# Kernel optimization log

Measured on AMD Instinct MI355X. Metric: run time of the kernel, lower is better.

## Reference

```python
"""Hybrid bidirectional encoder trunk with parallel head groups (Hymba-style).

Two consecutive layers are applied, with the same parameter arrays, to two request groups:
  x_prompt (BATCH, SEQ, D_MODEL), c_prompt (BATCH, D_MODEL)      -> y_prompt (BATCH, SEQ, D_MODEL)
  x_sample (DEC_BATCH, DEC_SEQ, D_MODEL), c_sample (DEC_BATCH, D_MODEL) -> y_sample (DEC_BATCH, DEC_SEQ, D_MODEL)
Each layer: adaLN-modulated RMSNorm -> one combined input projection whose columns are
partitioned among four parallel mixers (bidirectional chunked GLA, FNet Fourier mixing,
GQA with QK-RMSNorm and 2-D axial rotary, chunked gMLP spatial gating) plus a SiLU gate
path -> concat -> one output projection -> post RMSNorm -> gated residual add.
"""
import jax, jax.numpy as jnp
from jax import lax
import numpy as np

D_MODEL = 1024
BATCH = 4
SEQ = 4096
DEPTH = 2
DEC_BATCH = 2
DEC_SEQ = 8192

GRID_W = 64
A_HEADS = 4
A_DK = 32
A_DV = 64
A_W = A_HEADS * A_DV
A_KW = A_HEADS * A_DK
GLA_RANK = 16
GLA_GATE_NORM = 16.0
GLA_CHUNK = 64
B_GROUPS = 4
B_GC = 64
B_W = B_GROUPS * B_GC
C_HEADS = 8
C_KV = 2
C_HD = 64
C_W = C_HEADS * C_HD
C_KVW = C_KV * C_HD
Q_BLOCK = 128
ROPE_AXIS_DIM = C_HD // 2
ROPE_THETA = 10000.0
D_GROUPS = 4
D_GC = 64
D_W = D_GROUPS * D_GC
SGU_CHUNK = 128
D_MIX = A_W + B_W + C_W + D_W
IN_SPLITS = (A_KW, A_KW, A_W, 2 * GLA_RANK, B_W, C_W, C_KVW, C_KVW, D_W, D_W, D_MIX)
D_IN = 2 * A_KW + A_W + 2 * GLA_RANK + B_W + C_W + 2 * C_KVW + 2 * D_W + D_MIX
EPS = 1e-6


def rms_norm(x, g):
    xf = x.astype(jnp.float32)
    y = xf * lax.rsqrt(jnp.mean(xf * xf, axis=-1, keepdims=True) + EPS)
    return (y * g.astype(jnp.float32)).astype(x.dtype)


def gla_chunked(q, k, v, g, strict):
    """Chunked gated linear attention over positions (one direction).
    q, k, g: (B, N, H, dk); v: (B, N, H, dv); g = log forget gates (<= 0).
    o_t = sum_{s<=t (s<t if strict)} (q_t * prod_{r=s+1..t} a_r) . k_s  v_s
    """
    bsz, n, h, dk = q.shape
    dv = v.shape[-1]
    nc = n // GLA_CHUNK

    def chunks(t):
        return t.astype(jnp.float32).reshape(bsz, nc, GLA_CHUNK, h, t.shape[-1]).transpose(1, 0, 3, 2, 4)

    qc, kc, vc, gc = chunks(q), chunks(k), chunks(v), chunks(g)
    mask = jnp.tril(jnp.ones((GLA_CHUNK, GLA_CHUNK), dtype=bool), k=-1 if strict else 0)

    def step(state, inp):
        qi, ki, vi, gi = inp
        b = jnp.cumsum(gi, axis=-2)
        inter = jnp.einsum('bhtd,bhdv->bhtv', qi * jnp.exp(b), state)
        diff = b[:, :, :, None, :] - b[:, :, None, :, :]
        decay = jnp.exp(jnp.where(mask[:, :, None], diff, -jnp.inf))
        scores = jnp.einsum('bhtd,bhsd,bhtsd->bhts', qi, ki, decay)
        intra = jnp.einsum('bhts,bhsv->bhtv', scores, vi)
        b_last = b[:, :, -1:, :]
        state = jnp.exp(b_last[:, :, 0, :])[..., None] * state + jnp.einsum(
            'bhsd,bhsv->bhdv', ki * jnp.exp(b_last - b), vi)
        return state, inter + intra

    state0 = jnp.zeros((bsz, h, dk, dv), jnp.float32)
    _, out = lax.scan(step, state0, (qc, kc, vc, gc))
    return out.transpose(1, 0, 3, 2, 4).reshape(bsz, n, h, dv)


def gla_branch(q, k, v, lr, wg2_f, bg_f, wg2_b, bg_b, onorm_g):
    bsz, n, _ = q.shape
    q = q.reshape(bsz, n, A_HEADS, A_DK) * (A_DK ** -0.5)
    k = k.reshape(bsz, n, A_HEADS, A_DK)
    v = v.reshape(bsz, n, A_HEADS, A_DV)
    lr_f, lr_b = jnp.split(lr, 2, axis=-1)

    def log_gate(lr_d, w2, b2):
        logits = (lr_d @ w2 + b2).astype(jnp.float32)
        return (jax.nn.log_sigmoid(logits) / GLA_GATE_NORM).reshape(bsz, n, A_HEADS, A_DK)

    o_f = gla_chunked(q, k, v, log_gate(lr_f, wg2_f, bg_f), strict=False)
    flip = lambda t: jnp.flip(t, axis=1)
    o_b = flip(gla_chunked(flip(q), flip(k), flip(v), flip(log_gate(lr_b, wg2_b, bg_b)), strict=True))
    o = rms_norm(o_f + o_b, onorm_g)
    return o.reshape(bsz, n, A_W).astype(v.dtype)


def fnet_branch(u, fnet_w):
    bsz, n, _ = u.shape
    uf = u.astype(jnp.float32).reshape(bsz, n, B_GROUPS, B_GC)
    mixed = jnp.real(jnp.fft.fft2(uf, axes=(1, 3), norm="ortho"))
    return mixed.reshape(bsz, n, B_W).astype(u.dtype) @ fnet_w


def axial_rope_angles(n_tokens):
    rows = n_tokens // GRID_W
    row = jnp.repeat(jnp.arange(rows, dtype=jnp.float32), GRID_W)
    col = jnp.tile(jnp.arange(GRID_W, dtype=jnp.float32), rows)
    freqs = ROPE_THETA ** (-jnp.arange(0, ROPE_AXIS_DIM, 2, dtype=jnp.float32) / ROPE_AXIS_DIM)
    ang = jnp.concatenate([row[:, None] * freqs, col[:, None] * freqs], axis=-1)
    return jnp.cos(ang), jnp.sin(ang)


def apply_rope(x, cos, sin):
    xf = x.astype(jnp.float32).reshape(*x.shape[:-1], C_HD // 2, 2)
    x0, x1 = xf[..., 0], xf[..., 1]
    c = cos[None, :, None, :]
    s = sin[None, :, None, :]
    out = jnp.stack([x0 * c - x1 * s, x0 * s + x1 * c], axis=-1).reshape(x.shape)
    return out.astype(x.dtype)


def attention_branch(q, k, v, qn_g, kn_g):
    bsz, n, _ = q.shape
    nb = n // Q_BLOCK
    grp = C_HEADS // C_KV
    q = rms_norm(q.reshape(bsz, n, C_HEADS, C_HD), qn_g)
    k = rms_norm(k.reshape(bsz, n, C_KV, C_HD), kn_g)
    v = v.reshape(bsz, n, C_KV, C_HD)
    cos, sin = axial_rope_angles(n)
    q = apply_rope(q, cos, sin)
    k = apply_rope(k, cos, sin)
    qb = q.reshape(bsz, nb, Q_BLOCK, C_KV, grp, C_HD).transpose(1, 0, 3, 4, 2, 5)
    kt = k.transpose(0, 2, 1, 3)
    vt = v.transpose(0, 2, 1, 3)
    scale = C_HD ** -0.5

    def attend_block(qblk):
        s = jnp.einsum('bkgqd,bksd->bkgqs', qblk, kt).astype(jnp.float32) * scale
        p = jax.nn.softmax(s, axis=-1)
        return jnp.einsum('bkgqs,bksd->bkgqd', p.astype(vt.dtype), vt)

    o = lax.map(attend_block, qb)
    return o.transpose(1, 0, 4, 2, 3, 5).reshape(bsz, n, C_W)


def sgu_branch(u, v, norm_g, w_s, b_s):
    bsz, n, _ = u.shape
    nch = n // SGU_CHUNK
    vn = rms_norm(v, norm_g).reshape(bsz, nch, SGU_CHUNK, D_GROUPS, D_GC)
    mixed = jnp.einsum('gts,bnsgc->bntgc', w_s, vn) + b_s.T[None, None, :, :, None]
    return u * mixed.reshape(bsz, n, D_W)


def hybrid_layer(x, c, ada_w, ada_b, pre_g, post_g, w_in, gla_wg2_f, gla_bg_f, gla_wg2_b, gla_bg_b,
                 gla_onorm_g, fnet_w, q_norm_g, k_norm_g, sgu_norm_g, sgu_w, sgu_b, w_out):
    shift, scale, gate = jnp.split(jax.nn.silu(c) @ ada_w + ada_b, 3, axis=-1)
    h = rms_norm(x, pre_g) * (1 + scale[:, None, :]) + shift[:, None, :]
    proj = h @ w_in
    splits = [int(i) for i in np.cumsum(IN_SPLITS)[:-1]]
    a_q, a_k, a_v, a_lr, b_u, c_q, c_k, c_v, d_u, d_v, z = jnp.split(proj, splits, axis=-1)
    out_a = gla_branch(a_q, a_k, a_v, a_lr, gla_wg2_f, gla_bg_f, gla_wg2_b, gla_bg_b, gla_onorm_g)
    out_b = fnet_branch(b_u, fnet_w)
    out_c = attention_branch(c_q, c_k, c_v, q_norm_g, k_norm_g)
    out_d = sgu_branch(d_u, d_v, sgu_norm_g, sgu_w, sgu_b)
    mixed = jnp.concatenate([out_a, out_b, out_c, out_d], axis=-1) * jax.nn.silu(z)
    y = rms_norm(mixed @ w_out, post_g)
    return x + gate[:, None, :] * y


def setup_inputs(seed: int = 0) -> dict:
    key = jax.random.key(seed)
    ks = jax.random.split(key, 21)
    f32 = jnp.float32
    nrm = lambda k, shape, s: jax.random.normal(k, shape, f32) * s
    return {
        "x_prompt": nrm(ks[0], (BATCH, SEQ, D_MODEL), 1.0),
        "x_sample": nrm(ks[1], (DEC_BATCH, DEC_SEQ, D_MODEL), 1.0),
        "c_prompt": nrm(ks[2], (BATCH, D_MODEL), 1.0),
        "c_sample": nrm(ks[3], (DEC_BATCH, D_MODEL), 1.0),
        "ada_w": nrm(ks[4], (DEPTH, D_MODEL, 3 * D_MODEL), 0.5 * D_MODEL ** -0.5),
        "ada_b": nrm(ks[5], (DEPTH, 3 * D_MODEL), 0.02),
        "norm_pre_g": 1.0 + nrm(ks[6], (DEPTH, D_MODEL), 0.02),
        "norm_post_g": 1.0 + nrm(ks[7], (DEPTH, D_MODEL), 0.02),
        "w_in": nrm(ks[8], (DEPTH, D_MODEL, D_IN), D_MODEL ** -0.5),
        "gla_wg2_f": nrm(ks[9], (DEPTH, GLA_RANK, A_KW), GLA_RANK ** -0.5),
        "gla_bg_f": nrm(ks[10], (DEPTH, A_KW), 0.1),
        "gla_wg2_b": nrm(ks[11], (DEPTH, GLA_RANK, A_KW), GLA_RANK ** -0.5),
        "gla_bg_b": nrm(ks[12], (DEPTH, A_KW), 0.1),
        "gla_onorm_g": 1.0 + nrm(ks[13], (DEPTH, A_DV), 0.02),
        "fnet_w": nrm(ks[14], (DEPTH, B_W, B_W), B_W ** -0.5),
        "q_norm_g": 1.0 + nrm(ks[15], (DEPTH, C_HD), 0.02),
        "k_norm_g": 1.0 + nrm(ks[16], (DEPTH, C_HD), 0.02),
        "sgu_norm_g": 1.0 + nrm(ks[17], (DEPTH, D_W), 0.02),
        "sgu_w": nrm(ks[18], (DEPTH, D_GROUPS, SGU_CHUNK, SGU_CHUNK), SGU_CHUNK ** -0.5),
        "sgu_b": 1.0 + nrm(ks[19], (DEPTH, D_GROUPS, SGU_CHUNK), 0.02),
        "w_out": nrm(ks[20], (DEPTH, D_MIX, D_MODEL), D_MIX ** -0.5),
    }


def reference(x_prompt, x_sample, c_prompt, c_sample, ada_w, ada_b, norm_pre_g, norm_post_g, w_in,
              gla_wg2_f, gla_bg_f, gla_wg2_b, gla_bg_b, gla_onorm_g, fnet_w, q_norm_g, k_norm_g,
              sgu_norm_g, sgu_w, sgu_b, w_out):
    y_prompt = x_prompt
    y_sample = x_sample
    for l in range(DEPTH):
        layer_params = (ada_w[l], ada_b[l], norm_pre_g[l], norm_post_g[l], w_in[l],
                        gla_wg2_f[l], gla_bg_f[l], gla_wg2_b[l], gla_bg_b[l], gla_onorm_g[l],
                        fnet_w[l], q_norm_g[l], k_norm_g[l], sgu_norm_g[l], sgu_w[l], sgu_b[l], w_out[l])
        y_prompt = hybrid_layer(y_prompt, c_prompt, *layer_params)
        y_sample = hybrid_layer(y_sample, c_sample, *layer_params)
    return (y_prompt, y_sample)
```

## Files before the change

### kernel.hip

```cpp
#include <hip/hip_runtime.h>
#include <hip/hip_cooperative_groups.h>
#include <cstdio>
#include <cstdint>
namespace cg = cooperative_groups;
__device__ __forceinline__ int otid() { int t = threadIdx.x; asm volatile("" : "+v"(t)); return t; }
namespace pg8 {
#define PG8_LAS __attribute__((address_space(3)))
typedef unsigned short bf16_t;
typedef short bf16x8 __attribute__((ext_vector_type(8)));
typedef float f32x4 __attribute__((ext_vector_type(4)));
typedef unsigned u32x4 __attribute__((ext_vector_type(4)));
constexpr int BM = 256, BK = 64, HALF = 128, HTB = HALF * BK * 2  , STAGE_BYTES = 8 * HTB, NXCD = 8, WGM = 8;

__host__ __device__ __forceinline__ int lds_byte(int r, int c) { const int st = (r >> 4) * 2 + (c >> 5), rr = r & 15, cc = c & 31, ob = rr * 64 + cc * 2; return st * 1024 + (ob ^ (((ob >> 9) & 1) << 5)); }
__host__ __device__ __forceinline__ void stage_rc(int b, int& R, int& C) { const int st = b / 1024, sb = b % 1024, swz = sb ^ (((sb >> 9) & 1) << 5); R = (st >> 1) * 16 + swz / 64; C = (st & 1) * 32 + (swz % 64) / 2; }
__host__ __device__ __forceinline__ int perm32(int rho) { const int n = rho >> 4, i = rho & 15; return 8 * (i >> 2) + 4 * n + (i & 3); }

struct Unit { int pm, pn; };
struct Gemm { const bf16_t* A; const bf16_t* Bt; int M, N, K, lda, ldb; };

struct StaticOrder {
    int nM, nN, nwg, G, c;
    __host__ __device__ void init(int M, int N, int G_, int c_) { nM = M / BM; nN = N / BM; nwg = nM * nN; G = G_; c = c_; }
    __host__ __device__ bool next(int i, Unit& u) const {
// ... 394 lines not shown
constexpr int LDS_BYTES = 147456;
constexpr float EPSN = 1e-6f;
constexpr float ATT_C2 = 0.125f * 1.4426950408889634f;

struct Params {
    const float *xp, *xs, *cp, *cs, *ada_w, *ada_b, *pre_g, *post_g, *w_in, *wg2f, *bgf, *wg2b, *bgb, *onorm_g, *fnet_w, *qn_g, *kn_g, *sgu_ng, *sgu_w, *sgu_b, *w_out;
    float* out; unsigned char* ws;
};
typedef const float* cfp;
struct Ctx { float* out; unsigned char* ws; LAS cfp* tab; };

DI float bf2f(u16 v) { return __uint_as_float((unsigned)v << 16); }
DI float bflo(unsigned w) { return __uint_as_float(w << 16); }
DI float bfhi(unsigned w) { return __uint_as_float(w & 0xffff0000u); }
DI unsigned f2bf(float f) { unsigned u = __float_as_uint(f); return (u + 0x7fffu + ((u >> 16) & 1u)) >> 16; }
DI unsigned pk2(float lo, float hi) { return f2bf(lo) | (f2bf(hi) << 16); }
DI float wave_sum(float v) {
#pragma unroll
    for (int o = 1; o < 64; o <<= 1) v += __shfl_xor(v, o);
    return v;
}
using pg8::silu_f;
DI float logsig(float x) { return fminf(x, 0.f) - log1pf(__expf(-fabsf(x))); }
DI void seq_info(int s, int& row0, int& N) { if (s < 4) { row0 = s * 4096; N = 4096; } else { row0 = 16384 + (s - 4) * 8192; N = 8192; } }
DI int row_seq(int r) { return r < 16384 ? (r >> 12) : 4 + ((r - 16384) >> 13); }
DI void unpack8(const v4u r, float (&f)[8]) { f[0] = bflo(r.x); f[1] = bfhi(r.x); f[2] = bflo(r.y); f[3] = bfhi(r.y); f[4] = bflo(r.z); f[5] = bfhi(r.z); f[6] = bflo(r.w); f[7] = bfhi(r.w); }
DI v4u pack8(const float (&f)[8]) { v4u r; r.x = pk2(f[0], f[1]); r.y = pk2(f[2], f[3]); r.z = pk2(f[4], f[5]); r.w = pk2(f[6], f[7]); return r; }
#define LDS_WAIT() asm volatile("s_waitcnt lgkmcnt(0)" ::: "memory")


typedef short bf16x8_t __attribute__((ext_vector_type(8)));
typedef float f32x4_t __attribute__((ext_vector_type(4)));
DI bf16x8_t ldfrag(const LAS u16* base, int pitch, int row0, int k0, int lane) { return *(const LAS bf16x8_t*)(base + (row0 + (lane & 15)) * pitch + k0 + 8 * (lane >> 4)); }
#define MFMA16(a, b, c) __builtin_amdgcn_mfma_f32_16x16x32_bf16((a), (b), (c), 0, 0, 0)
DI float wave_prefix(float g, int lane) {
#pragma unroll
    for (int o = 1; o < 64; o <<= 1) { const float t = __shfl_up(g, o); if (lane >= o) g += t; }
    return g; }
DI float wave_suffix(float g, int lane) {
#pragma unroll
    for (int o = 1; o < 64; o <<= 1) { const float t = __shfl_down(g, o); if (lane + o < 64) g += t; }
    return g; }
DI int win_src_col(int j) {
    if (j < 1280) return 2080 + j;
    if (j < 1792) return 800 + (j - 1280);
    if (j < 1920) return 1312 + (j - 1792);
    if (j < 2048) return 1440 + (j - 1920);
    const int q = j - 2048;
    if (q < 512) return q;
    if (q < 768) return -1;
    if (q < 1024) return 544 + (q - 768);
    if (q < 1280) return 1568 + (q - 1024);
    return 1824 + (q - 1280);
}
DI void transpose_item(const float* W, int ldw, int src_n0, int K, u16* WT, int dst_n0, int k0, LAS float* scr, int lane) {
    float tv[32];
#pragma unroll
    for (int i = 0; i < 32; ++i) tv[i] = W[(size_t)(k0 + 2 * i + (lane >> 5)) * ldw + src_n0 + (lane & 31)];
#pragma unroll
    for (int i = 0; i < 32; ++i) scr[(2 * i + (lane >> 5)) * 33 + (lane & 31)] = tv[i];
    LDS_WAIT();
    const int c = lane & 7;
#pragma unroll
    for (int j = 0; j < 4; ++j) { const int n = (lane >> 3) + 8 * j; const LAS float* s = scr + (8 * c) * 33 + n;
        v4u o; o.x = pk2(s[0 * 33], s[1 * 33]); o.y = pk2(s[2 * 33], s[3 * 33]); o.z = pk2(s[4 * 33], s[5 * 33]); o.w = pk2(s[6 * 33], s[7 * 33]);
        *(v4u*)(WT + (size_t)(dst_n0 + n) * K + k0 + 8 * c) = o; }
// ... 104 lines not shown
        for (int r = 0; r < 2; ++r) { const int row = rowb + r;
            const int s = row_seq(row); int row0, N; seq_info(s, row0, N); const int pos = row - row0;
            const float coord = (i < 16) ? (float)(pos >> 6) : (float)(pos & 63);
            float sn, cs; sincosf(coord * freq, &sn, &cs);
            unsigned* ptr = (unsigned*)(P1 + (size_t)row * P1P + P1_Q);
            const size_t cidx = ((size_t)row0 * 2 + (size_t)(lane >> 5) * N + pos) * 32 + i;
#pragma unroll
            for (int it = 0; it < 5; ++it) { const bool isq = it < 4;
                const unsigned w = wv[r][it]; const float x0 = bflo(w), x1 = bfhi(w);
                float ss = x0 * x0 + x1 * x1;
#pragma unroll
                for (int o = 1; o < 32; o <<= 1) ss += __shfl_xor(ss, o);
                const float rstd = 1.f / sqrtf(ss * (1.f / 64.f) + EPSN);
                const float y0 = x0 * rstd * (isq ? gq0 : gk0), y1 = x1 * rstd * (isq ? gq1 : gk1);
                float o0 = y0 * cs - y1 * sn, o1 = y0 * sn + y1 * cs;
                if (isq) { ptr[it * 64 + lane] = pk2(o0 * ATT_C2, o1 * ATT_C2); } else { KC[cidx] = pk2(o0, o1); } }
            VC[cidx] = wv[r][5]; }
    }
}
DI void gla_scan_cols(LAS float* Gf, LAS float* Gb, int lane) {
    LAS float* G = (lane >> 5) ? Gb : Gf; const int d = lane & 31; float v[64];
#pragma unroll
    for (int i = 0; i < 64; ++i) v[i] = G[i * 33 + d];
    if (lane >> 5) {
#pragma unroll
        for (int i = 62; i >= 0; --i) v[i] += v[i + 1];
    } else {
#pragma unroll
        for (int i = 1; i < 64; ++i) v[i] += v[i - 1];
    }
#pragma unroll
    for (int i = 0; i < 64; ++i) G[i * 33 + d] = v[i];
}
DI void gla_local_item(const Ctx& p, int l, int item, LAS float* F) {
    const int tid = otid(), lane = tid & 63, w = tid >> 6; const int gc = item >> 2, h = item & 3; const size_t rb = (size_t)gc * 64;
    const u16* P2 = (const u16*)(p.ws + WS_P2);
    LAS float* Gf = F; LAS float* Gb = Gf + 2112; LAS float* Kx = Gb + 2112; LAS u16* KDT = (LAS u16*)(Kx + 2112); LAS u16* VT = KDT + 2 * 32 * 72;
    { const int t2 = tid & 255, i = t2 >> 2, c = t2 & 3; const u16* r = P2 + (rb + i) * P2P + h * 32 + c * 8; float f[8];
        const int dirb = tid >> 8; const float* bias = p.tab[dirb ? 12 : 10] + l * 128 + h * 32 + c * 8; LAS float* G = dirb ? Gb : Gf;
        unpack8(*(const v4u*)(r + (dirb ? P2_GB : P2_GF)), f);
#pragma unroll
        for (int q = 0; q < 8; ++q) G[i * 33 + c * 8 + q] = logsig(f[q] + bias[q]) * (1.f / 16.f);
        if (!dirb) { unpack8(*(const v4u*)(r + P2_AK), f);
#pragma unroll
            for (int q = 0; q < 8; ++q) Kx[i * 33 + c * 8 + q] = f[q]; } }
    { const int i = tid >> 3, c = tid & 7; const v4u raw = *(const v4u*)(P2 + (rb + i) * P2P + P2_AV + h * 64 + c * 8);
        const unsigned ww[4] = {raw.x, raw.y, raw.z, raw.w};
#pragma unroll
        for (int q = 0; q < 4; ++q) { VT[(c * 8 + 2 * q) * 72 + i] = (u16)(ww[q] & 0xffffu); VT[(c * 8 + 2 * q + 1) * 72 + i] = (u16)(ww[q] >> 16); } }
    __syncthreads();
    if (w == 0) gla_scan_cols(Gf, Gb, lane);
    __syncthreads();
    u16* GS = (u16*)(p.ws + WS_HB + HB_GS); float* DEC = (float*)(p.ws + WS_DEC); const size_t slot = (size_t)(gc * 4 + h) * 2;
#pragma unroll
    for (int r = 0; r < 8; ++r) { const int e = tid + r * 512, i = e & 63, d = (e >> 6) & 31, dir = e >> 11; const LAS float* G = dir ? Gb : Gf;
        const float bl = G[(dir ? 0 : 63) * 33 + d];
        KDT[(dir * 32 + d) * 72 + i] = (u16)f2bf(Kx[i * 33 + d] * __expf(bl - G[i * 33 + d])); }
    if (tid < 64) { const int dir = tid >> 5, d = tid & 31; DEC[(slot + dir) * 32 + d] = __expf((dir ? Gb : Gf)[(dir ? 0 : 63) * 33 + d]); }
    __syncthreads();
    { const int dir = w >> 2, mt = (w >> 1) & 1;
#pragma unroll
        for (int q = 0; q < 2; ++q) { const int nt = (w & 1) * 2 + q; f32x4_t acc = {0.f, 0.f, 0.f, 0.f};
#pragma unroll
            for (int ks = 0; ks < 2; ++ks) acc = MFMA16(ldfrag(KDT + dir * 32 * 72, 72, mt * 16, ks * 32, lane), ldfrag(VT, 72, nt * 16, ks * 32, lane), acc);
#pragma unroll
            for (int j = 0; j < 4; ++j) GS[(slot + dir) * 2048 + (mt * 16 + 4 * (lane >> 4) + j) * 64 + nt * 16 + (lane & 15)] = (u16)f2bf(acc[j]); } }
    __syncthreads();
}
DI void sgu_item(const Ctx& p, int l, int item, LAS float* F) {
    const int tid = otid(), lane = tid & 63, w = tid >> 6; const int ch = item >> 2, g = item & 3; const size_t rb = (size_t)ch * 128;
    const u16* P2 = (const u16*)(p.ws + WS_P2); u16* P1 = (u16*)p.out;
    LAS float* OUTF = F; LAS u16* WB = (LAS u16*)(F + 128 * 65); LAS u16* VNT = WB + 128 * 136;
    { const int row = tid >> 2, qt = tid & 3; const u16* dv = P2 + (rb + row) * P2P + P2_DV; float ss = 0.f; float f[8];
#pragma unroll
        for (int c = 0; c < 8; ++c) { unpack8(*(const v4u*)(dv + qt * 64 + c * 8), f);
#pragma unroll
            for (int q = 0; q < 8; ++q) ss += f[q] * f[q]; }
        ss += __shfl_xor(ss, 1); ss += __shfl_xor(ss, 2);
        const float rstd = 1.f / sqrtf(ss * (1.f / 256.f) + EPSN); const float* ng = p.tab[17] + l * 256 + g * 64 + qt * 16;
#pragma unroll
        for (int c = 0; c < 2; ++c) { unpack8(*(const v4u*)(dv + g * 64 + qt * 16 + c * 8), f);
#pragma unroll
            for (int q = 0; q < 8; ++q) VNT[(qt * 16 + c * 8 + q) * 136 + row] = (u16)f2bf(f[q] * rstd * ng[c * 8 + q]); } }
    { const float* wsrc = p.tab[18] + (size_t)(l * 4 + g) * 16384;
#pragma unroll
        for (int r = 0; r < 8; ++r) { const int idx = tid + r * 512, t = idx >> 5, s4 = (idx & 31) * 4; const v4f v = *(const v4f*)(wsrc + idx * 4);
            v2u o; o.x = pk2(v.x, v.y); o.y = pk2(v.z, v.w); *(LAS v2u*)(WB + t * 136 + s4) = o; } }
    __syncthreads();
    {
#pragma unroll
        for (int nt = 0; nt < 4; ++nt) { f32x4_t acc = {0.f, 0.f, 0.f, 0.f};
#pragma unroll
            for (int ks = 0; ks < 4; ++ks) acc = MFMA16(ldfrag(WB, 136, w * 16, ks * 32, lane), ldfrag(VNT, 136, nt * 16, ks * 32, lane), acc);
#pragma unroll
            for (int j = 0; j < 4; ++j) OUTF[(w * 16 + 4 * (lane >> 4) + j) * 65 + nt * 16 + (lane & 15)] = acc[j]; } }
    __syncthreads();
#pragma unroll
    for (int r = 0; r < 2; ++r) { const int task = tid + r * 512, t = task >> 3, c8 = (task & 7) * 8; float acc[8];
#pragma unroll
        for (int e = 0; e < 8; ++e) acc[e] = OUTF[t * 65 + c8 + e];
        const float bias = p.tab[19][(l * 4 + g) * 128 + t];
        float uu[8], zz[8]; unpack8(*(const v4u*)(P2 + (rb + t) * P2P + P2_DU + g * 64 + c8), uu);
        u16* mz = P1 + (rb + t) * P1P + 1024 + g * 64 + c8; unpack8(*(const v4u*)mz, zz);
#pragma unroll
        for (int e = 0; e < 8; ++e) acc[e] = (acc[e] + bias) * uu[e] * silu_f(zz[e]);
        *(v4u*)mz = pack8(acc); }
    __syncthreads();
}
template <int N1> DI void fnet1_body(const Ctx& p, int row0, int N, int n2, int cb, LAS float* F) {
    constexpr int PN = N1 + 8, MT = N1 / 16, NTW = MT;
    const int tid = otid(), lane = tid & 63, w = tid >> 6;
    const u16* P2 = (const u16*)(p.ws + WS_P2); u16* TP = (u16*)(p.ws + WS_HB + HB_TP);
    const u16* Cg = (const u16*)(p.ws + WS_DFT) + (N1 == 64 ? 0 : 8192); const u16* Sg = Cg + N1 * N1;
    LAS float* tw = F; LAS u16* XT = (LAS u16*)(F + 256); LAS u16* FC = XT + 128 * PN; LAS u16* FS = FC + N1 * PN; LAS u16* OUT = FC;
#pragma unroll
    for (int r = 0; r < N1 / 32; ++r) { const int idx = tid + r * 512, n1 = idx >> 4, c = idx & 15; const v4u raw = *(const v4u*)(P2 + (size_t)(row0 + n1 * 64 + n2) * P2P + P2_BU + cb * 128 + c * 8);
        const unsigned ww[4] = {raw.x, raw.y, raw.z, raw.w};
#pragma unroll
        for (int q = 0; q < 4; ++q) { XT[(c * 8 + 2 * q) * PN + n1] = (u16)(ww[q] & 0xffffu); XT[(c * 8 + 2 * q + 1) * PN + n1] = (u16)(ww[q] >> 16); } }
#pragma unroll
    for (int r = 0; r < N1 * N1 / 8 / 512; ++r) { const int idx = tid + r * 512, k1 = idx / (N1 / 8), c = idx % (N1 / 8);
        *(LAS v4u*)(FC + k1 * PN + c * 8) = *(const v4u*)(Cg + k1 * N1 + c * 8); *(LAS v4u*)(FS + k1 * PN + c * 8) = *(const v4u*)(Sg + k1 * N1 + c * 8); }
    if (tid < N1) { const float ph = 2.f * (float)((n2 * tid) & (N - 1)) / (float)N; tw[2 * tid] = cospif(ph); tw[2 * tid + 1] = sinpif(ph); }
    __syncthreads();
    f32x4_t ac[NTW], as[NTW];
#pragma unroll
    for (int q = 0; q < NTW; ++q) { const int id = w + 8 * q, mt = id % MT, nt = id / MT; ac[q] = (f32x4_t){0.f, 0.f, 0.f, 0.f}; as[q] = ac[q];
#pragma unroll
        for (int ks = 0; ks < N1 / 32; ++ks) { const bf16x8_t b = ldfrag(XT, PN, nt * 16, ks * 32, lane);
            ac[q] = MFMA16(ldfrag(FC, PN, mt * 16, ks * 32, lane), b, ac[q]); as[q] = MFMA16(ldfrag(FS, PN, mt * 16, ks * 32, lane), b, as[q]); } }
    __syncthreads();
    const float scale = 1.f / sqrtf((float)N1);
#pragma unroll
    for (int q = 0; q < NTW; ++q) { const int id = w + 8 * q, mt = id % MT, nt = id / MT;
#pragma unroll
        for (int j = 0; j < 4; ++j) { const int k1 = mt * 16 + 4 * (lane >> 4) + j, col = nt * 16 + (lane & 15); const float cw = tw[2 * k1], sw = tw[2 * k1 + 1];
            const float tr = ac[q][j], ti = -as[q][j];
            OUT[k1 * 256 + col] = (u16)f2bf((tr * cw + ti * sw) * scale); OUT[k1 * 256 + 128 + col] = (u16)f2bf((ti * cw - tr * sw) * scale); } }
    __syncthreads();
#pragma unroll
    for (int r = 0; r < N1 / 16; ++r) { const int idx = tid + r * 512, k1 = idx >> 5, c = idx & 31;
        const v4u v = *(const LAS v4u*)(OUT + k1 * 256 + c * 8);
        *(v4u*)(TP + (size_t)(row0 + k1 * 64 + n2) * 512 + (c >> 4) * 256 + cb * 128 + (c & 15) * 8) = v; }
    __syncthreads();
}
DI void fnet1_item(const Ctx& p, int item, LAS float* F) {
    const int s = item >> 7, r = item & 127, n2 = r >> 1, cb = r & 1; int row0, N; seq_info(s, row0, N);
    if (N == 4096) fnet1_body<64>(p, row0, N, n2, cb, F); else fnet1_body<128>(p, row0, N, n2, cb, F);
}
DI void fnet2_item(const Ctx& p, int item, LAS float* F) {
    const int tid = otid(), lane = tid & 63, w = tid >> 6; int s, k1; if (item < 256) { s = item >> 6; k1 = item & 63; } else { s = 4 + ((item - 256) >> 7); k1 = (item - 256) & 127; }
    int row0, N; seq_info(s, row0, N); const int N1 = N >> 6;
    u16* P2 = (u16*)(p.ws + WS_P2); const u16* TP = (const u16*)(p.ws + WS_HB + HB_TP); const u16* Cg = (const u16*)(p.ws + WS_DFT); const u16* Sg = Cg + 4096;
    LAS u16* BT = (LAS u16*)F; LAS u16* A1 = BT + 256 * 136; LAS u16* A2 = A1 + 64 * 136; LAS u16* OUT = BT;
#pragma unroll
    for (int r = 0; r < 8; ++r) { const int idx = tid + r * 512, n2 = idx >> 6, c = idx & 63; const v4u raw = *(const v4u*)(TP + (size_t)(row0 + k1 * 64 + n2) * 512 + c * 8);
        const unsigned ww[4] = {raw.x, raw.y, raw.z, raw.w}; const int col0 = (c & 31) * 8, kk = (c >> 5) * 64 + n2;
#pragma unroll
        for (int q = 0; q < 4; ++q) { BT[(col0 + 2 * q) * 136 + kk] = (u16)(ww[q] & 0xffffu); BT[(col0 + 2 * q + 1) * 136 + kk] = (u16)(ww[q] >> 16); } }
    { const int k2 = tid >> 3, c8 = (tid & 7) * 8; const v4u c = *(const v4u*)(Cg + k2 * 64 + c8), sv = *(const v4u*)(Sg + k2 * 64 + c8); const v4u ns = sv ^ (v4u){0x80008000u, 0x80008000u, 0x80008000u, 0x80008000u};
        *(LAS v4u*)(A1 + k2 * 136 + c8) = c; *(LAS v4u*)(A1 + k2 * 136 + 64 + c8) = sv; *(LAS v4u*)(A2 + k2 * 136 + c8) = ns; *(LAS v4u*)(A2 + k2 * 136 + 64 + c8) = c; }
    __syncthreads();
    f32x4_t acc[16]; const LAS u16* Aw = (w < 4) ? A1 : A2; const int mt = w & 3;
#pragma unroll
    for (int nt = 0; nt < 16; ++nt) { acc[nt] = (f32x4_t){0.f, 0.f, 0.f, 0.f};
#pragma unroll
        for (int ks = 0; ks < 4; ++ks) acc[nt] = MFMA16(ldfrag(Aw, 136, mt * 16, ks * 32, lane), ldfrag(BT, 136, nt * 16, ks * 32, lane), acc[nt]); }
    __syncthreads();
#pragma unroll
    for (int nt = 0; nt < 16; ++nt)
#pragma unroll
        for (int j = 0; j < 4; ++j) OUT[(mt * 16 + 4 * (lane >> 4) + j) * 512 + (w >> 2) * 256 + nt * 16 + (lane & 15)] = (u16)f2bf(acc[nt][j] * 0.125f);
    __syncthreads();
#pragma unroll
    for (int r = 0; r < 8; ++r) { const int idx = tid + r * 512, k2 = idx >> 6, c = idx & 63; const v4u v = *(const LAS v4u*)(OUT + k2 * 512 + c * 8);
        *(v4u*)(P2 + (size_t)(row0 + k1 + N1 * k2) * P2P + P2_U + c * 8) = v; }
    __syncthreads();
}
DI void gla_scan_item(const Ctx& p, int item) {
    const int tid = otid(); const int chain = item >> 2, e = (item & 3) * 512 + tid; const int s = chain >> 3, h = (chain >> 1) & 3, dir = chain & 1;
    int row0, N; seq_info(s, row0, N); const int NC = N >> 6, gc0 = row0 >> 6, d = e >> 6;
    u16* GS = (u16*)(p.ws + WS_HB + HB_GS); const float* DEC = (const float*)(p.ws + WS_DEC);
    float S = 0.f;
    for (int st = 0; st < NC; st += 32) { u16 tmp[32]; float dc[32];
#pragma unroll
        for (int u = 0; u < 32; ++u) { const int c = dir ? NC - 1 - (st + u) : st + u; const size_t slot = (size_t)((gc0 + c) * 4 + h) * 2 + dir; tmp[u] = GS[slot * 2048 + e]; dc[u] = DEC[slot * 32 + d]; }
#pragma unroll
        for (int u = 0; u < 32; ++u) { const int c = dir ? NC - 1 - (st + u) : st + u; const size_t slot = (size_t)((gc0 + c) * 4 + h) * 2 + dir; GS[slot * 2048 + e] = (u16)f2bf(S); S = dc[u] * S + bf2f(tmp[u]); } }
}
DI void gla_out_item(const Ctx& p, int l, int item, LAS float* F) {
    const int tid = otid(), lane = tid & 63, w = tid >> 6; const int gc = item >> 2, h = item & 3; const size_t rb = (size_t)gc * 64;
    const u16* P2 = (const u16*)(p.ws + WS_P2); u16* P1 = (u16*)p.out;
    LAS float* Gf = F; LAS float* Gb = Gf + 2112; LAS float* Qx = Gb + 2112; LAS float* Kx = Qx + 2112; LAS float* O = Kx + 2112;
    LAS u16* QF = (LAS u16*)(O + 64 * 65); LAS u16* KF = QF + 64 * 40; LAS u16* QB = KF + 64 * 40; LAS u16* KB = QB + 64 * 40;
    LAS u16* VT = KB + 64 * 40; LAS u16* SC = VT + 64 * 72; LAS u16* SFT = SC + 64 * 72; LAS u16* SBT = SFT + 64 * 40;
    const u16* GS = (const u16*)(p.ws + WS_HB + HB_GS); const size_t slot = (size_t)(gc * 4 + h) * 2;
    { const int t2 = tid & 255, i = t2 >> 2, c = t2 & 3; const u16* r = P2 + (rb + i) * P2P + h * 32 + c * 8; float f[8];
        const int dirb = tid >> 8; LAS float* d0 = dirb ? Kx : Qx; LAS float* d1 = dirb ? Gb : Gf; const float* bias = p.tab[dirb ? 12 : 10] + l * 128 + h * 32 + c * 8;
        unpack8(*(const v4u*)(r + (dirb ? P2_AK : P2_AQ)), f);
#pragma unroll
        for (int q = 0; q < 8; ++q) d0[i * 33 + c * 8 + q] = f[q];
        unpack8(*(const v4u*)(r + (dirb ? P2_GB : P2_GF)), f);
#pragma unroll
        for (int q = 0; q < 8; ++q) d1[i * 33 + c * 8 + q] = logsig(f[q] + bias[q]) * (1.f / 16.f); }
    { const int i = tid >> 3, c = tid & 7; const v4u raw = *(const v4u*)(P2 + (rb + i) * P2P + P2_AV + h * 64 + c * 8);
        const unsigned ww[4] = {raw.x, raw.y, raw.z, raw.w};
#pragma unroll
        for (int q = 0; q < 4; ++q) { VT[(c * 8 + 2 * q) * 72 + i] = (u16)(ww[q] & 0xffffu); VT[(c * 8 + 2 * q + 1) * 72 + i] = (u16)(ww[q] >> 16); } }
    { const int e4 = tid * 4, d = e4 >> 6, v = e4 & 63; const v2u a = *(const v2u*)(GS + slot * 2048 + e4), b = *(const v2u*)(GS + (slot + 1) * 2048 + e4);
        SFT[(v + 0) * 40 + d] = (u16)(a.x & 0xffffu); SFT[(v + 1) * 40 + d] = (u16)(a.x >> 16); SFT[(v + 2) * 40 + d] = (u16)(a.y & 0xffffu); SFT[(v + 3) * 40 + d] = (u16)(a.y >> 16);
        SBT[(v + 0) * 40 + d] = (u16)(b.x & 0xffffu); SBT[(v + 1) * 40 + d] = (u16)(b.x >> 16); SBT[(v + 2) * 40 + d] = (u16)(b.y & 0xffffu); SBT[(v + 3) * 40 + d] = (u16)(b.y >> 16); }
    __syncthreads();
    if (w == 0) gla_scan_cols(Gf, Gb, lane);
    __syncthreads();
#pragma unroll
    for (int r = 0; r < 4; ++r) { const int e = tid + r * 512, i = e & 63, d = e >> 6, a = i * 33 + d; const float q = Qx[a] * 0.17677669529663687f, k = Kx[a], bf = Gf[a], bb = Gb[a];
        QF[i * 40 + d] = (u16)f2bf(q * __expf(bf)); KF[i * 40 + d] = (u16)f2bf(k * __expf(-bf)); QB[i * 40 + d] = (u16)f2bf(q * __expf(bb)); KB[i * 40 + d] = (u16)f2bf(k * __expf(-bb)); }
    __syncthreads();
#pragma unroll
    for (int q = 0; q < 2; ++q) { const int id = 2 * w + q, ti = id >> 2, si = id & 3; const f32x4_t z4 = {0.f, 0.f, 0.f, 0.f}; f32x4_t acc;
        if (si < ti) acc = MFMA16(ldfrag(QF, 40, ti * 16, 0, lane), ldfrag(KF, 40, si * 16, 0, lane), z4);
        else if (si > ti) acc = MFMA16(ldfrag(QB, 40, ti * 16, 0, lane), ldfrag(KB, 40, si * 16, 0, lane), z4);
        else { const f32x4_t af = MFMA16(ldfrag(QF, 40, ti * 16, 0, lane), ldfrag(KF, 40, si * 16, 0, lane), z4), ab = MFMA16(ldfrag(QB, 40, ti * 16, 0, lane), ldfrag(KB, 40, si * 16, 0, lane), z4);
#pragma unroll
            for (int j = 0; j < 4; ++j) acc[j] = ((lane & 15) <= 4 * (lane >> 4) + j) ? af[j] : ab[j]; }
#pragma unroll
        for (int j = 0; j < 4; ++j) SC[(ti * 16 + 4 * (lane >> 4) + j) * 72 + si * 16 + (lane & 15)] = (u16)f2bf(acc[j]); }
    __syncthreads();
#pragma unroll
    for (int q = 0; q < 2; ++q) { const int id = 2 * w + q, ti = id >> 2, vi = id & 3; f32x4_t acc = {0.f, 0.f, 0.f, 0.f};
        acc = MFMA16(ldfrag(SC, 72, ti * 16, 0, lane), ldfrag(VT, 72, vi * 16, 0, lane), acc);
        acc = MFMA16(ldfrag(SC, 72, ti * 16, 32, lane), ldfrag(VT, 72, vi * 16, 32, lane), acc);
        acc = MFMA16(ldfrag(QF, 40, ti * 16, 0, lane), ldfrag(SFT, 40, vi * 16, 0, lane), acc);
        acc = MFMA16(ldfrag(QB, 40, ti * 16, 0, lane), ldfrag(SBT, 40, vi * 16, 0, lane), acc);
#pragma unroll
        for (int j = 0; j < 4; ++j) O[(ti * 16 + 4 * (lane >> 4) + j) * 65 + vi * 16 + (lane & 15)] = acc[j]; }
    __syncthreads();
    { const int t = tid >> 3, v8 = (tid & 7) * 8; float acc[8]; float ss = 0.f;
#pragma unroll
        for (int e = 0; e < 8; ++e) { acc[e] = O[t * 65 + v8 + e]; ss += acc[e] * acc[e]; }
        ss += __shfl_xor(ss, 1); ss += __shfl_xor(ss, 2); ss += __shfl_xor(ss, 4);
        const float rstd = 1.f / sqrtf(ss * (1.f / 64.f) + EPSN);
        u16* mz = P1 + (rb + t) * P1P + h * 64 + v8; float zz[8]; unpack8(*(const v4u*)mz, zz);
#pragma unroll
        for (int e = 0; e < 8; ++e) acc[e] = acc[e] * rstd * p.tab[13][l * 64 + v8 + e] * silu_f(zz[e]);
        *(v4u*)mz = pack8(acc); }
    __syncthreads();
}
#define XB_TMO      128
#define XB_XCNT(j)  (256  + 64 * (j))
#define XB_XSUB(j)  (1280 + 64 * (j))
#define XB_XGEN(j)  (2304 + 64 * (j))
#define XB_TOP      3328
#define XB_TOPGEN   3392
#define XCD_BAR_WORDS 3456
#define XB_SPIN_CAP (1u << 18)

__device__ __forceinline__ unsigned xb_ld(unsigned* p)              { return __hip_atomic_load(p, __ATOMIC_RELAXED, __HIP_MEMORY_SCOPE_AGENT); }
__device__ __forceinline__ unsigned xb_add(unsigned* p, unsigned v) { return __hip_atomic_fetch_add(p, v, __ATOMIC_RELAXED, __HIP_MEMORY_SCOPE_AGENT); }
__device__ __forceinline__ unsigned xb_xcc_id() { return (unsigned)__builtin_amdgcn_s_getreg((3 << 11) | 20) & 0xFu; }
#define XB_SPIN(cond, bar) do { unsigned _sp = 0; while (cond) { __builtin_amdgcn_s_sleep(1); \
    if ((++_sp & 255u) == 0u) { if (xb_ld(&(bar)[XB_TMO])) break; if (_sp > XB_SPIN_CAP) { atomicAdd(&(bar)[XB_TMO], 1u); break; } } } } while (0)

struct XcdBarrier {
    unsigned* bar; unsigned x;
    volatile LAS unsigned* st;
};

__device__ __forceinline__ XcdBarrier xcd_barrier_post(unsigned* bar, volatile LAS unsigned* st) {
    XcdBarrier b; b.bar = bar; b.x = xb_xcc_id(); b.st = st;
    if (threadIdx.x == 0) (void)xb_add(&bar[XB_XCNT(b.x)], 1u);
    return b;
}
__device__ __forceinline__ void xcd_barrier_complete(unsigned* bar, unsigned x, unsigned& nloc, unsigned& nx) {
    const unsigned G = gridDim.x * gridDim.y * gridDim.z;
    unsigned sum, cnt, mine, sp = 0u;
// ... 49 lines not shown
    cg::grid_group grid = cg::this_grid();
    LAS unsigned char* L = (LAS unsigned char*)lds; LAS float* F = (LAS float*)lds;
    const int G = gridDim.x, bid = blockIdx.x;
    Ctx p; p.out = kp.out; p.ws = kp.ws; p.tab = (LAS cfp*)(L + 131072);
    if (otid() == 0) { p.tab[0] = kp.xp; p.tab[1] = kp.xs; p.tab[2] = kp.cp; p.tab[3] = kp.cs; p.tab[4] = kp.ada_w; p.tab[5] = kp.ada_b; p.tab[6] = kp.pre_g; p.tab[7] = kp.post_g; p.tab[8] = kp.w_in;
        p.tab[9] = kp.wg2f; p.tab[10] = kp.bgf; p.tab[11] = kp.wg2b; p.tab[12] = kp.bgb; p.tab[13] = kp.onorm_g; p.tab[14] = kp.fnet_w; p.tab[15] = kp.qn_g; p.tab[16] = kp.kn_g; p.tab[17] = kp.sgu_ng;
        p.tab[18] = kp.sgu_w; p.tab[19] = kp.sgu_b; p.tab[20] = kp.w_out; }
    volatile LAS unsigned* bst = (volatile LAS unsigned*)(L + 131072 + 256);
    if (otid() < 4) bst[otid()] = 0u;
    __syncthreads();
    const XcdBarrier xbar = xcd_barrier_post((unsigned*)(p.ws + WS_BAR), bst);
    u16* P1 = (u16*)p.out; u16* P2 = (u16*)(p.ws + WS_P2); u16* HB = (u16*)(p.ws + WS_HB); u16* U0 = (u16*)(p.ws + WS_U0);


#if PH & 1
    phase0(p, L);
#endif
    grid.sync();
    for (int step = 0; step < 12; ++step) {
        const int l = step / 6, ph = step % 6;
        bool do_gemm = false; pg8::Gemm g{nullptr, nullptr, T_TOK, 0, 0, 0, 0}; pg8::EpiX E{0, nullptr, 0, nullptr, 0, 0};
        if (ph == 0) {
#if PH & 2
            phaseA(p, l);
#endif
        } else if (ph == 1) {
            g.A = HB; g.Bt = (const u16*)(p.ws + WS_WIN) + (size_t)l * 3584 * 1024; g.N = 3584; g.K = 1024; g.lda = 1024; g.ldb = 1024;
            E.mode = 0; E.O1 = P1; E.ld1 = P1P; E.O2 = P2; E.ld2 = P2P; do_gemm = true;
        } else if (ph == 2) {
#if PH & 4
            qk_prep(p, l);
#endif
#if PH & 8
            for (int it = bid; it < 2048; it += G) gla_local_item(p, l, it, F);
#endif
#if PH & 16
            for (int it = bid; it < 1024; it += G) sgu_item(p, l, it, F);
#endif
#if PH & 32
            for (int it = bid; it < 768; it += G) fnet1_item(p, it, F);
#endif
        } else if (ph == 3) {
#if PH & 64
            for (int it = bid; it < 192; it += G) gla_scan_item(p, it);
#endif
#if PH & 128
            for (int it = bid; it < 512; it += G) fnet2_item(p, it, F);
#endif
            __syncthreads();
#ifndef SKIP_ATTN
            for (int u = ((G & 7) == 0 ? (bid & 7) * (G >> 3) + (bid >> 3) : bid); u < 1024; u += G) {
                int s, h, qb;
                if (u < 512) { s = u >> 7; const int r = u & 127; h = r >> 4; qb = r & 15; } else { const int u2 = u - 512; s = 4 + (u2 >> 8); const int r = u2 & 255; h = r >> 5; qb = r & 31; }
                int row0, N; seq_info(s, row0, N);
                const attn_body::bf16* Pb = (const attn_body::bf16*)P1;
                const attn_body::bf16* KCb = (const attn_body::bf16*)(p.ws + WS_HB + HB_KC) + ((size_t)row0 * 2 + (size_t)(h >> 2) * N) * 64;
                const attn_body::bf16* VCb = (const attn_body::bf16*)(p.ws + WS_HB + HB_VC) + ((size_t)row0 * 2 + (size_t)(h >> 2) * N) * 64;
                attn_body::attn_unit<8>(Pb + (size_t)(row0 + qb * 256) * P1P + P1_Q + h * 64, KCb, VCb,
                                        (attn_body::bf16*)P1 + (size_t)(row0 + qb * 256) * P1P + 512 + h * 64, N >> 6, (char*)lds);
            }
#endif
        } else if (ph == 4) {
#if PH & 256
            for (int it = bid; it < 2048; it += G) gla_out_item(p, l, it, F);
#endif
            g.A = P2 + P2_U; g.Bt = (const u16*)(p.ws + WS_WF) + (size_t)l * 131072; g.N = 256; g.K = 512; g.lda = P2P; g.ldb = 512;
            E.mode = 2; E.O1 = P1; E.ld1 = P1P; E.col_off = 256; do_gemm = true;
        } else {
            g.A = P1; g.Bt = (const u16*)(p.ws + WS_WOUT) + (size_t)l * 1024 * 1280; g.N = 1024; g.K = 1280; g.lda = P1P; g.ldb = 1280;
            E.mode = 1; E.O1 = (l == 0) ? U0 : HB; E.ld1 = 1024; do_gemm = true;
        }
#if GM
        if (do_gemm) { pg8::StaticOrder S; S.init(T_TOK, g.N, G, bid); pg8::gemm_phase<pg8::EpiX, pg8::StaticOrder, PG8_ALIGN, PG8_SP2>(L, g, S, E); }
#endif
        xcd_barrier(xbar);
    }
#if PH & 2
    phaseA(p, 2);
#endif
}

extern "C" void kernel_launch(void* const* d_in, const int* in_sizes, int n_in, void* d_out, int out_size, void* d_ws, size_t ws_size, hipStream_t stream) {
    static int grid = 0;
    if (grid == 0) {
        if (n_in != 21 || out_size != T_TOK * 1024 || ws_size < WS_END) { fprintf(stderr, "kernel_launch: unexpected sizes n_in %d out %d ws %zu\n", n_in, out_size, ws_size); grid = -1; return; }
        int dev = 0, cus = 0, per_cu = 0;
        (void)hipGetDevice(&dev); (void)hipDeviceGetAttribute(&cus, hipDeviceAttributeMultiprocessorCount, dev);
        if (hipFuncSetAttribute((const void*)fwd_kernel, hipFuncAttributeMaxDynamicSharedMemorySize, LDS_BYTES) != hipSuccess) { fprintf(stderr, "kernel_launch: hipFuncSetAttribute failed\n"); grid = -1; return; }
        if (hipOccupancyMaxActiveBlocksPerMultiprocessor(&per_cu, (const void*)fwd_kernel, 512, LDS_BYTES) != hipSuccess || per_cu < 1) { fprintf(stderr, "kernel_launch: occupancy query gave %d\n", per_cu); per_cu = 1; }
        (void)hipGetLastError();
        grid = cus * 1;
        fprintf(stderr, "kernel_launch: grid %d (per_cu %d) ws %zu\n", grid, per_cu, ws_size);
    }
    if (grid < 0) return;
    Params p{};
    const float** pp = (const float**)&p;
    for (int i = 0; i < 21; ++i) pp[i] = (const float*)d_in[i];
// ... 8 lines not shown
```

Baseline: 2.352 ms.

## Prefetch next GLA item loads and use LDS transpose reads in FNet

The GLA local and output item loops now issue the global loads for the next work item before processing the current one, so memory latency overlaps with compute. The SGU item loads its u/z operands at kernel start instead of in the epilogue. The FNet stages stop scattering transposed bf16 elements into LDS one at a time; they store rows with vector writes and read MFMA B fragments through ds_read_tr16_b64 transpose loads. This adds register pressure from the held prefetch data and changes LDS layouts and pitches.

```diff
diff --git a/kernel.hip b/kernel.hip
--- a/kernel.hip
+++ b/kernel.hip
@@ -450,6 +450,12 @@
 typedef short bf16x8_t __attribute__((ext_vector_type(8)));
 typedef float f32x4_t __attribute__((ext_vector_type(4)));
 DI bf16x8_t ldfrag(const LAS u16* base, int pitch, int row0, int k0, int lane) { return *(const LAS bf16x8_t*)(base + (row0 + (lane & 15)) * pitch + k0 + 8 * (lane >> 4)); }
+typedef short s16x4_t __attribute__((ext_vector_type(4)));
+DI bf16x8_t ldfrag_tr(const LAS u16* base, int pitch, int k0, int n0, int lane) {
+    const LAS u16* a0 = base + (k0 + 8 * (lane >> 4) + ((lane & 15) >> 2)) * pitch + n0 + 4 * (lane & 3);
+    const s16x4_t lo = __builtin_amdgcn_ds_read_tr16_b64_v4i16((LAS s16x4_t*)a0), hi = __builtin_amdgcn_ds_read_tr16_b64_v4i16((LAS s16x4_t*)(a0 + 4 * pitch));
+    return (bf16x8_t){lo[0], lo[1], lo[2], lo[3], hi[0], hi[1], hi[2], hi[3]};
+}
 #define MFMA16(a, b, c) __builtin_amdgcn_mfma_f32_16x16x32_bf16((a), (b), (c), 0, 0, 0)
 DI float wave_prefix(float g, int lane) {
 #pragma unroll
@@ -620,19 +626,27 @@
 #pragma unroll
     for (int i = 0; i < 64; ++i) G[i * 33 + d] = v[i];
 }
-DI void gla_local_item(const Ctx& p, int l, int item, LAS float* F) {
+struct GLoad { v4u g, k, v; };
+DI GLoad gla_local_load(const Ctx& p, int item) {
+    const int tid = otid(); const int gc = item >> 2, h = item & 3; const size_t rb = (size_t)gc * 64; const u16* P2 = (const u16*)(p.ws + WS_P2); GLoad r;
+    { const int t2 = tid & 255, i = t2 >> 2, c = t2 & 3; const u16* q = P2 + (rb + i) * P2P + h * 32 + c * 8; const int dirb = tid >> 8;
+        r.g = *(const v4u*)(q + (dirb ? P2_GB : P2_GF)); r.k = *(const v4u*)(q + P2_AK); }
+    { const int i = tid >> 3, c = tid & 7; r.v = *(const v4u*)(P2 + (rb + i) * P2P + P2_AV + h * 64 + c * 8); }
+    return r;
+}
+DI void gla_local_item(const Ctx& p, int l, int item, LAS float* F, const GLoad ld) {
     const int tid = otid(), lane = tid & 63, w = tid >> 6; const int gc = item >> 2, h = item & 3; const size_t rb = (size_t)gc * 64;
     const u16* P2 = (const u16*)(p.ws + WS_P2);
     LAS float* Gf = F; LAS float* Gb = Gf + 2112; LAS float* Kx = Gb + 2112; LAS u16* KDT = (LAS u16*)(Kx + 2112); LAS u16* VT = KDT + 2 * 32 * 72;
     { const int t2 = tid & 255, i = t2 >> 2, c = t2 & 3; const u16* r = P2 + (rb + i) * P2P + h * 32 + c * 8; float f[8];
         const int dirb = tid >> 8; const float* bias = p.tab[dirb ? 12 : 10] + l * 128 + h * 32 + c * 8; LAS float* G = dirb ? Gb : Gf;
-        unpack8(*(const v4u*)(r + (dirb ? P2_GB : P2_GF)), f);
+        unpack8(ld.g, f);
 #pragma unroll
         for (int q = 0; q < 8; ++q) G[i * 33 + c * 8 + q] = logsig(f[q] + bias[q]) * (1.f / 16.f);
-        if (!dirb) { unpack8(*(const v4u*)(r + P2_AK), f);
+        if (!dirb) { unpack8(ld.k, f);
 #pragma unroll
             for (int q = 0; q < 8; ++q) Kx[i * 33 + c * 8 + q] = f[q]; } }
-    { const int i = tid >> 3, c = tid & 7; const v4u raw = *(const v4u*)(P2 + (rb + i) * P2P + P2_AV + h * 64 + c * 8);
+    { const int i = tid >> 3, c = tid & 7; const v4u raw = ld.v;
         const unsigned ww[4] = {raw.x, raw.y, raw.z, raw.w};
 #pragma unroll
         for (int q = 0; q < 4; ++q) { VT[(c * 8 + 2 * q) * 72 + i] = (u16)(ww[q] & 0xffffu); VT[(c * 8 + 2 * q + 1) * 72 + i] = (u16)(ww[q] >> 16); } }
@@ -659,6 +673,9 @@
     const int tid = otid(), lane = tid & 63, w = tid >> 6; const int ch = item >> 2, g = item & 3; const size_t rb = (size_t)ch * 128;
     const u16* P2 = (const u16*)(p.ws + WS_P2); u16* P1 = (u16*)p.out;
     LAS float* OUTF = F; LAS u16* WB = (LAS u16*)(F + 128 * 65); LAS u16* VNT = WB + 128 * 136;
+    v4u pu[2], pz[2];
+#pragma unroll
+    for (int r = 0; r < 2; ++r) { const int task = tid + r * 512, t = task >> 3, c8 = (task & 7) * 8; pu[r] = *(const v4u*)(P2 + (rb + t) * P2P + P2_DU + g * 64 + c8); pz[r] = *(const v4u*)(P1 + (rb + t) * P1P + 1024 + g * 64 + c8); }
     { const int row = tid >> 2, qt = tid & 3; const u16* dv = P2 + (rb + row) * P2P + P2_DV; float ss = 0.f; float f[8];
 #pragma unroll
         for (int c = 0; c < 8; ++c) { unpack8(*(const v4u*)(dv + qt * 64 + c * 8), f);
@@ -688,8 +705,8 @@
 #pragma unroll
         for (int e = 0; e < 8; ++e) acc[e] = OUTF[t * 65 + c8 + e];
         const float bias = p.tab[19][(l * 4 + g) * 128 + t];
-        float uu[8], zz[8]; unpack8(*(const v4u*)(P2 + (rb + t) * P2P + P2_DU + g * 64 + c8), uu);
-        u16* mz = P1 + (rb + t) * P1P + 1024 + g * 64 + c8; unpack8(*(const v4u*)mz, zz);
+        float uu[8], zz[8]; unpack8(pu[r], uu);
+        u16* mz = P1 + (rb + t) * P1P + 1024 + g * 64 + c8; unpack8(pz[r], zz);
 #pragma unroll
         for (int e = 0; e < 8; ++e) acc[e] = (acc[e] + bias) * uu[e] * silu_f(zz[e]);
         *(v4u*)mz = pack8(acc); }
@@ -700,12 +717,10 @@
     const int tid = otid(), lane = tid & 63, w = tid >> 6;
     const u16* P2 = (const u16*)(p.ws + WS_P2); u16* TP = (u16*)(p.ws + WS_HB + HB_TP);
     const u16* Cg = (const u16*)(p.ws + WS_DFT) + (N1 == 64 ? 0 : 8192); const u16* Sg = Cg + N1 * N1;
-    LAS float* tw = F; LAS u16* XT = (LAS u16*)(F + 256); LAS u16* FC = XT + 128 * PN; LAS u16* FS = FC + N1 * PN; LAS u16* OUT = FC;
+    LAS float* tw = F; LAS u16* XT = (LAS u16*)(F + 256); LAS u16* FC = XT + N1 * 136; LAS u16* FS = FC + N1 * PN; LAS u16* OUT = FC;
 #pragma unroll
     for (int r = 0; r < N1 / 32; ++r) { const int idx = tid + r * 512, n1 = idx >> 4, c = idx & 15; const v4u raw = *(const v4u*)(P2 + (size_t)(row0 + n1 * 64 + n2) * P2P + P2_BU + cb * 128 + c * 8);
-        const unsigned ww[4] = {raw.x, raw.y, raw.z, raw.w};
-#pragma unroll
-        for (int q = 0; q < 4; ++q) { XT[(c * 8 + 2 * q) * PN + n1] = (u16)(ww[q] & 0xffffu); XT[(c * 8 + 2 * q + 1) * PN + n1] = (u16)(ww[q] >> 16); } }
+        *(LAS v4u*)(XT + n1 * 136 + c * 8) = raw; }
 #pragma unroll
     for (int r = 0; r < N1 * N1 / 8 / 512; ++r) { const int idx = tid + r * 512, k1 = idx / (N1 / 8), c = idx % (N1 / 8);
         *(LAS v4u*)(FC + k1 * PN + c * 8) = *(const v4u*)(Cg + k1 * N1 + c * 8); *(LAS v4u*)(FS + k1 * PN + c * 8) = *(const v4u*)(Sg + k1 * N1 + c * 8); }
@@ -715,7 +730,7 @@
 #pragma unroll
     for (int q = 0; q < NTW; ++q) { const int id = w + 8 * q, mt = id % MT, nt = id / MT; ac[q] = (f32x4_t){0.f, 0.f, 0.f, 0.f}; as[q] = ac[q];
 #pragma unroll
-        for (int ks = 0; ks < N1 / 32; ++ks) { const bf16x8_t b = ldfrag(XT, PN, nt * 16, ks * 32, lane);
+        for (int ks = 0; ks < N1 / 32; ++ks) { const bf16x8_t b = ldfrag_tr(XT, 136, ks * 32, nt * 16, lane);
             ac[q] = MFMA16(ldfrag(FC, PN, mt * 16, ks * 32, lane), b, ac[q]); as[q] = MFMA16(ldfrag(FS, PN, mt * 16, ks * 32, lane), b, as[q]); } }
     __syncthreads();
     const float scale = 1.f / sqrtf((float)N1);
@@ -740,12 +755,10 @@
     const int tid = otid(), lane = tid & 63, w = tid >> 6; int s, k1; if (item < 256) { s = item >> 6; k1 = item & 63; } else { s = 4 + ((item - 256) >> 7); k1 = (item - 256) & 127; }
     int row0, N; seq_info(s, row0, N); const int N1 = N >> 6;
     u16* P2 = (u16*)(p.ws + WS_P2); const u16* TP = (const u16*)(p.ws + WS_HB + HB_TP); const u16* Cg = (const u16*)(p.ws + WS_DFT); const u16* Sg = Cg + 4096;
-    LAS u16* BT = (LAS u16*)F; LAS u16* A1 = BT + 256 * 136; LAS u16* A2 = A1 + 64 * 136; LAS u16* OUT = BT;
+    LAS u16* BT = (LAS u16*)F; LAS u16* A1 = BT + 128 * 264; LAS u16* A2 = A1 + 64 * 136; LAS u16* OUT = BT;
 #pragma unroll
     for (int r = 0; r < 8; ++r) { const int idx = tid + r * 512, n2 = idx >> 6, c = idx & 63; const v4u raw = *(const v4u*)(TP + (size_t)(row0 + k1 * 64 + n2) * 512 + c * 8);
-        const unsigned ww[4] = {raw.x, raw.y, raw.z, raw.w}; const int col0 = (c & 31) * 8, kk = (c >> 5) * 64 + n2;
-#pragma unroll
-        for (int q = 0; q < 4; ++q) { BT[(col0 + 2 * q) * 136 + kk] = (u16)(ww[q] & 0xffffu); BT[(col0 + 2 * q + 1) * 136 + kk] = (u16)(ww[q] >> 16); } }
+        *(LAS v4u*)(BT + ((c >> 5) * 64 + n2) * 264 + (c & 31) * 8) = raw; }
     { const int k2 = tid >> 3, c8 = (tid & 7) * 8; const v4u c = *(const v4u*)(Cg + k2 * 64 + c8), sv = *(const v4u*)(Sg + k2 * 64 + c8); const v4u ns = sv ^ (v4u){0x80008000u, 0x80008000u, 0x80008000u, 0x80008000u};
         *(LAS v4u*)(A1 + k2 * 136 + c8) = c; *(LAS v4u*)(A1 + k2 * 136 + 64 + c8) = sv; *(LAS v4u*)(A2 + k2 * 136 + c8) = ns; *(LAS v4u*)(A2 + k2 * 136 + 64 + c8) = c; }
     __syncthreads();
@@ -753,7 +766,7 @@
 #pragma unroll
     for (int nt = 0; nt < 16; ++nt) { acc[nt] = (f32x4_t){0.f, 0.f, 0.f, 0.f};
 #pragma unroll
-        for (int ks = 0; ks < 4; ++ks) acc[nt] = MFMA16(ldfrag(Aw, 136, mt * 16, ks * 32, lane), ldfrag(BT, 136, nt * 16, ks * 32, lane), acc[nt]); }
+        for (int ks = 0; ks < 4; ++ks) acc[nt] = MFMA16(ldfrag(Aw, 136, mt * 16, ks * 32, lane), ldfrag_tr(BT, 264, ks * 32, nt * 16, lane), acc[nt]); }
     __syncthreads();
 #pragma unroll
     for (int nt = 0; nt < 16; ++nt)
@@ -776,7 +789,16 @@
 #pragma unroll
         for (int u = 0; u < 32; ++u) { const int c = dir ? NC - 1 - (st + u) : st + u; const size_t slot = (size_t)((gc0 + c) * 4 + h) * 2 + dir; GS[slot * 2048 + e] = (u16)f2bf(S); S = dc[u] * S + bf2f(tmp[u]); } }
 }
-DI void gla_out_item(const Ctx& p, int l, int item, LAS float* F) {
+struct OLoad { v4u qk, g, v, z; v2u sf, sb; };
+DI OLoad gla_out_load(const Ctx& p, int item) {
+    const int tid = otid(); const int gc = item >> 2, h = item & 3; const size_t rb = (size_t)gc * 64; const u16* P2 = (const u16*)(p.ws + WS_P2); const u16* P1 = (const u16*)p.out; OLoad r;
+    { const int t2 = tid & 255, i = t2 >> 2, c = t2 & 3; const u16* q = P2 + (rb + i) * P2P + h * 32 + c * 8; const int dirb = tid >> 8;
+        r.qk = *(const v4u*)(q + (dirb ? P2_AK : P2_AQ)); r.g = *(const v4u*)(q + (dirb ? P2_GB : P2_GF)); }
+    { const int i = tid >> 3, c = tid & 7; r.v = *(const v4u*)(P2 + (rb + i) * P2P + P2_AV + h * 64 + c * 8); r.z = *(const v4u*)(P1 + (rb + i) * P1P + h * 64 + c * 8); }
+    { const u16* GS = (const u16*)(p.ws + WS_HB + HB_GS); const size_t slot = (size_t)(gc * 4 + h) * 2; const int e4 = tid * 4; r.sf = *(const v2u*)(GS + slot * 2048 + e4); r.sb = *(const v2u*)(GS + (slot + 1) * 2048 + e4); }
+    return r;
+}
+DI void gla_out_item(const Ctx& p, int l, int item, LAS float* F, const OLoad ld) {
     const int tid = otid(), lane = tid & 63, w = tid >> 6; const int gc = item >> 2, h = item & 3; const size_t rb = (size_t)gc * 64;
     const u16* P2 = (const u16*)(p.ws + WS_P2); u16* P1 = (u16*)p.out;
     LAS float* Gf = F; LAS float* Gb = Gf + 2112; LAS float* Qx = Gb + 2112; LAS float* Kx = Qx + 2112; LAS float* O = Kx + 2112;
@@ -785,17 +807,17 @@
     const u16* GS = (const u16*)(p.ws + WS_HB + HB_GS); const size_t slot = (size_t)(gc * 4 + h) * 2;
     { const int t2 = tid & 255, i = t2 >> 2, c = t2 & 3; const u16* r = P2 + (rb + i) * P2P + h * 32 + c * 8; float f[8];
         const int dirb = tid >> 8; LAS float* d0 = dirb ? Kx : Qx; LAS float* d1 = dirb ? Gb : Gf; const float* bias = p.tab[dirb ? 12 : 10] + l * 128 + h * 32 + c * 8;
-        unpack8(*(const v4u*)(r + (dirb ? P2_AK : P2_AQ)), f);
+        unpack8(ld.qk, f);
 #pragma unroll
         for (int q = 0; q < 8; ++q) d0[i * 33 + c * 8 + q] = f[q];
-        unpack8(*(const v4u*)(r + (dirb ? P2_GB : P2_GF)), f);
+        unpack8(ld.g, f);
 #pragma unroll
         for (int q = 0; q < 8; ++q) d1[i * 33 + c * 8 + q] = logsig(f[q] + bias[q]) * (1.f / 16.f); }
-    { const int i = tid >> 3, c = tid & 7; const v4u raw = *(const v4u*)(P2 + (rb + i) * P2P + P2_AV + h * 64 + c * 8);
+    { const int i = tid >> 3, c = tid & 7; const v4u raw = ld.v;
         const unsigned ww[4] = {raw.x, raw.y, raw.z, raw.w};
 #pragma unroll
         for (int q = 0; q < 4; ++q) { VT[(c * 8 + 2 * q) * 72 + i] = (u16)(ww[q] & 0xffffu); VT[(c * 8 + 2 * q + 1) * 72 + i] = (u16)(ww[q] >> 16); } }
-    { const int e4 = tid * 4, d = e4 >> 6, v = e4 & 63; const v2u a = *(const v2u*)(GS + slot * 2048 + e4), b = *(const v2u*)(GS + (slot + 1) * 2048 + e4);
+    { const int e4 = tid * 4, d = e4 >> 6, v = e4 & 63; const v2u a = ld.sf, b = ld.sb;
         SFT[(v + 0) * 40 + d] = (u16)(a.x & 0xffffu); SFT[(v + 1) * 40 + d] = (u16)(a.x >> 16); SFT[(v + 2) * 40 + d] = (u16)(a.y & 0xffffu); SFT[(v + 3) * 40 + d] = (u16)(a.y >> 16);
         SBT[(v + 0) * 40 + d] = (u16)(b.x & 0xffffu); SBT[(v + 1) * 40 + d] = (u16)(b.x >> 16); SBT[(v + 2) * 40 + d] = (u16)(b.y & 0xffffu); SBT[(v + 3) * 40 + d] = (u16)(b.y >> 16); }
     __syncthreads();
@@ -829,7 +851,7 @@
         for (int e = 0; e < 8; ++e) { acc[e] = O[t * 65 + v8 + e]; ss += acc[e] * acc[e]; }
         ss += __shfl_xor(ss, 1); ss += __shfl_xor(ss, 2); ss += __shfl_xor(ss, 4);
         const float rstd = 1.f / sqrtf(ss * (1.f / 64.f) + EPSN);
-        u16* mz = P1 + (rb + t) * P1P + h * 64 + v8; float zz[8]; unpack8(*(const v4u*)mz, zz);
+        u16* mz = P1 + (rb + t) * P1P + h * 64 + v8; float zz[8]; unpack8(ld.z, zz);
 #pragma unroll
         for (int e = 0; e < 8; ++e) acc[e] = acc[e] * rstd * p.tab[13][l * 64 + v8 + e] * silu_f(zz[e]);
         *(v4u*)mz = pack8(acc); }
@@ -945,7 +967,7 @@
             qk_prep(p, l);
 #endif
 #if PH & 8
-            for (int it = bid; it < 2048; it += G) gla_local_item(p, l, it, F);
+            { GLoad nx = gla_local_load(p, bid < 2048 ? bid : 0); for (int it = bid; it < 2048; it += G) { const GLoad cur = nx; if (it + G < 2048) nx = gla_local_load(p, it + G); gla_local_item(p, l, it, F, cur); } }
 #endif
 #if PH & 16
             for (int it = bid; it < 1024; it += G) sgu_item(p, l, it, F);
@@ -975,7 +997,7 @@
 #endif
         } else if (ph == 4) {
 #if PH & 256
-            for (int it = bid; it < 2048; it += G) gla_out_item(p, l, it, F);
+            { OLoad nx = gla_out_load(p, bid < 2048 ? bid : 0); for (int it = bid; it < 2048; it += G) { const OLoad cur = nx; if (it + G < 2048) nx = gla_out_load(p, it + G); gla_out_item(p, l, it, F, cur); } }
 #endif
             g.A = P2 + P2_U; g.Bt = (const u16*)(p.ws + WS_WF) + (size_t)l * 131072; g.N = 256; g.K = 512; g.lda = P2P; g.ldb = 512;
             E.mode = 2; E.O1 = P1; E.ld1 = P1P; E.col_off = 256; do_gemm = true;
```

Result: faster. 2.300 ms (-2.2%).
